# Performance work log

Hardware: AMD Instinct MI355X
Metric: run time of the kernel (lower is better)

## Reference

```python
import math
import jax, jax.numpy as jnp
from jax import lax
import numpy as np

D_MODEL = 1024
BATCH = 2
SEQ = 16384
DEPTH = 1
DEC_BATCH = 32
DEC_SEQ = 16
PAST_LEN = 4096

CHUNK = 64
A_HEADS = 8
A_HEAD_DIM = 64
A_WIDTH = A_HEADS * A_HEAD_DIM
A_PREV_CHUNKS = 8
A_WINDOW = (A_PREV_CHUNKS + 1) * CHUNK
A_REL_MAX = 2 * CHUNK
B_HEADS = 4
B_HEAD_DIM = 64
B_VDIM = 2 * B_HEAD_DIM
B_WIDTH = B_HEADS * B_VDIM
M_TOKENS = 256
M_HEADS = 4
M_HEAD_DIM = D_MODEL // M_HEADS
D_FF = 2816
N_BRANCH = 2
IN_COLS = 3 * A_WIDTH + 3 * B_WIDTH
IN_SPLITS = [A_WIDTH, 2 * A_WIDTH, 3 * A_WIDTH, 3 * A_WIDTH + B_WIDTH, 3 * A_WIDTH + 2 * B_WIDTH]
Q_BLOCK = 128
N_NORMS = 9
NORM_EPS = 1e-6
NEG_INF = -1e30


def rmsnorm(x, g):
    x32 = x.astype(jnp.float32)
    y = x32 * lax.rsqrt(jnp.mean(x32 * x32, axis=-1, keepdims=True) + NORM_EPS)
    return (y * g.astype(jnp.float32)).astype(x.dtype)


def swiglu(x, w_up, w_down):
    gate, up = jnp.split(x @ w_up, 2, axis=-1)
    return (jax.nn.silu(gate) * up) @ w_down


def alibi_slopes():
    return jnp.asarray(2.0 ** (-8.0 * np.arange(1, B_HEADS + 1) / B_HEADS), dtype=jnp.float32)


def band_attend(q, k, v, pos_q, pos_k, rel_bias):
    cq = pos_q[:, None] // CHUNK
    ck = pos_k[None, :] // CHUNK
    ok = (pos_k[None, :] >= 0) & (ck <= cq) & (ck >= cq - A_PREV_CHUNKS)
    rel = jnp.clip(pos_q[:, None] - pos_k[None, :], -A_REL_MAX, A_REL_MAX) + A_REL_MAX
    bias = rel_bias.astype(jnp.float32)[:, rel]
    s = jnp.einsum('nqhd,nkhd->nhqk', q, k).astype(jnp.float32) * (A_HEAD_DIM ** -0.5) + bias
    p = jax.nn.softmax(jnp.where(ok, s, NEG_INF), axis=-1).astype(v.dtype)
    return jnp.einsum('nhqk,nkhd->nqhd', p, v)


def band_attn_prompt(q, k, v, rel_bias):
    n, s_len = q.shape[:2]
    nc = s_len // CHUNK
    pad = A_PREV_CHUNKS * CHUNK
    kp = jnp.pad(k, ((0, 0), (pad, 0), (0, 0), (0, 0)))
    vp = jnp.pad(v, ((0, 0), (pad, 0), (0, 0), (0, 0)))
    qc = q.reshape(n, nc, CHUNK, A_HEADS, A_HEAD_DIM).swapaxes(0, 1)

    def one_chunk(args):
        c, qi = args
        kb = lax.dynamic_slice_in_dim(kp, c * CHUNK, A_WINDOW, axis=1)
        vb = lax.dynamic_slice_in_dim(vp, c * CHUNK, A_WINDOW, axis=1)
        pos_q = c * CHUNK + jnp.arange(CHUNK, dtype=jnp.int32)
        pos_k = (c - A_PREV_CHUNKS) * CHUNK + jnp.arange(A_WINDOW, dtype=jnp.int32)
        return band_attend(qi, kb, vb, pos_q, pos_k, rel_bias)

    o = lax.map(one_chunk, (jnp.arange(nc, dtype=jnp.int32), qc))
    return o.swapaxes(0, 1).reshape(n, s_len, A_HEADS, A_HEAD_DIM)


def diff_attend(q, k, v, pos_q, pos_k, lam, subln_g, lam_init):
    ok = (pos_k[None, :] // CHUNK) <= (pos_q[:, None] // CHUNK)
    dist = jnp.abs(pos_q[:, None] - pos_k[None, :]).astype(jnp.float32)
    bias = -alibi_slopes()[:, None, None] * dist
    s = jnp.einsum('nqhcd,nkhcd->nhcqk', q, k).astype(jnp.float32) * (B_HEAD_DIM ** -0.5) + bias[:, None]
    p = jax.nn.softmax(jnp.where(ok, s, NEG_INF), axis=-1)
    w = (p[:, :, 0] - lam * p[:, :, 1]).astype(v.dtype)
    o = jnp.einsum('nhqk,nkhe->nqhe', w, v)
    return rmsnorm(o, subln_g) * (1.0 - lam_init)


def diff_attn_prompt(q, k, v, lam, subln_g, lam_init):
    n, s_len = q.shape[:2]
    nb = s_len // Q_BLOCK
    pos_k = jnp.arange(s_len, dtype=jnp.int32)
    qb = q.reshape(n, nb, Q_BLOCK, B_HEADS, 2, B_HEAD_DIM).swapaxes(0, 1)

    def one_block(args):
        i, qi = args
        pos_q = i * Q_BLOCK + jnp.arange(Q_BLOCK, dtype=jnp.int32)
        return diff_attend(qi, k, v, pos_q, pos_k, lam, subln_g, lam_init)

    o = lax.map(one_block, (jnp.arange(nb, dtype=jnp.int32), qb))
    return o.swapaxes(0, 1).reshape(n, s_len, B_HEADS, B_VDIM)


def mem_kv(mem, g, w_mkv):
    n, m, _ = mem.shape
    k, v = jnp.split(rmsnorm(mem, g) @ w_mkv, 2, axis=-1)
    return k.reshape(n, m, M_HEADS, M_HEAD_DIM), v.reshape(n, m, M_HEADS, M_HEAD_DIM)


def mem_attend(xn, mk, mv, w_mq, w_mo):
    n, t, _ = xn.shape
    q = (xn @ w_mq).reshape(n, t, M_HEADS, M_HEAD_DIM)
    s = jnp.einsum('nqhd,nkhd->nhqk', q, mk).astype(jnp.float32) * (M_HEAD_DIM ** -0.5)
    p = jax.nn.softmax(s, axis=-1).astype(mv.dtype)
    o = jnp.einsum('nhqk,nkhd->nqhd', p, mv).reshape(n, t, D_MODEL)
    return o @ w_mo


def pre_mixer(x, g, up1, down1, w_in, w_gate, b_gate):
    h = x + 0.5 * rmsnorm(swiglu(rmsnorm(x, g[0]), up1, down1), g[1])
    u = rmsnorm(h, g[2])
    n, t, _ = u.shape
    qa, ka, va, qb, kb, vb = jnp.split(u @ w_in, IN_SPLITS, axis=-1)
    qa = qa.reshape(n, t, A_HEADS, A_HEAD_DIM)
    ka = ka.reshape(n, t, A_HEADS, A_HEAD_DIM)
    va = va.reshape(n, t, A_HEADS, A_HEAD_DIM)
    qb = qb.reshape(n, t, B_HEADS, 2, B_HEAD_DIM)
    kb = kb.reshape(n, t, B_HEADS, 2, B_HEAD_DIM)
    vb = vb.reshape(n, t, B_HEADS, B_VDIM)
    gates = jax.nn.sigmoid((u @ w_gate + b_gate).astype(jnp.float32)).astype(u.dtype)
    gates = gates.reshape(n, t, N_BRANCH, D_MODEL)
    return h, gates, qa, ka, va, qb, kb, vb


def post_mixer(h, ya, yb, gates, mk, mv, g, w_br_a, w_br_b, w_out, w_mq, w_mo, up2, down2):
    n, t, _ = h.shape
    merged = (gates[:, :, 0] * (ya.reshape(n, t, A_WIDTH) @ w_br_a)
              + gates[:, :, 1] * (yb.reshape(n, t, B_WIDTH) @ w_br_b))
    h = h + rmsnorm(merged @ w_out, g[3])
    h = h + rmsnorm(mem_attend(rmsnorm(h, g[4]), mk, mv, w_mq, w_mo), g[5])
    return h + 0.5 * rmsnorm(swiglu(rmsnorm(h, g[7]), up2, down2), g[8])


def _normal(k, shape, scale):
    return jax.random.normal(k, shape, jnp.float32) * scale


def setup_inputs(seed: int = 0) -> dict:
    key = jax.random.key(seed)
    ks = jax.random.split(key, 32)
    la = min(A_WINDOW, PAST_LEN)
    d_in = D_MODEL ** -0.5
    return {
        'x_prompt': _normal(ks[0], (BATCH, SEQ, D_MODEL), 1.0),
        'x_sample': _normal(ks[1], (DEC_BATCH, DEC_SEQ, D_MODEL), 1.0),
        'cache_a_k': _normal(ks[2], (DEPTH, DEC_BATCH, la, A_HEADS, A_HEAD_DIM), 1.0),
        'cache_a_v': _normal(ks[3], (DEPTH, DEC_BATCH, la, A_HEADS, A_HEAD_DIM), 1.0),
        'cache_b_k': _normal(ks[4], (DEPTH, DEC_BATCH, PAST_LEN, B_HEADS, 2, B_HEAD_DIM), 1.0),
        'cache_b_v': _normal(ks[5], (DEPTH, DEC_BATCH, PAST_LEN, B_HEADS, B_VDIM), 1.0),
        'cache_mem_k': _normal(ks[6], (DEPTH, DEC_BATCH, M_TOKENS, M_HEADS, M_HEAD_DIM), 1.0),
        'cache_mem_v': _normal(ks[7], (DEPTH, DEC_BATCH, M_TOKENS, M_HEADS, M_HEAD_DIM), 1.0),
        'mem_prompt': _normal(ks[8], (BATCH, M_TOKENS, D_MODEL), 1.0),
        'w_in': _normal(ks[9], (DEPTH, D_MODEL, IN_COLS), d_in),
        'w_gate': _normal(ks[10], (DEPTH, D_MODEL, N_BRANCH * D_MODEL), d_in),
        'b_gate': _normal(ks[11], (DEPTH, N_BRANCH * D_MODEL), 0.1),
        'rel_bias': _normal(ks[12], (DEPTH, A_HEADS, 2 * A_REL_MAX + 1), 0.5),
        'lam_qk': _normal(ks[13], (DEPTH, 4, B_HEAD_DIM), 0.1),
        'subln_g': 1.0 + _normal(ks[14], (DEPTH, B_VDIM), 0.05),
        'w_br_a': _normal(ks[15], (DEPTH, A_WIDTH, D_MODEL), A_WIDTH ** -0.5),
        'w_br_b': _normal(ks[16], (DEPTH, B_WIDTH, D_MODEL), B_WIDTH ** -0.5),
        'w_out': _normal(ks[17], (DEPTH, D_MODEL, D_MODEL), d_in),
        'w_mq': _normal(ks[18], (DEPTH, D_MODEL, D_MODEL), d_in),
        'w_mkv': _normal(ks[19], (DEPTH, D_MODEL, 2 * D_MODEL), d_in),
        'w_mo': _normal(ks[20], (DEPTH, D_MODEL, D_MODEL), d_in),
        'norm_g': 1.0 + _normal(ks[21], (DEPTH, N_NORMS, D_MODEL), 0.05),
        'ffn1_up': _normal(ks[22], (DEPTH, D_MODEL, 2 * D_FF), d_in),
        'ffn1_down': _normal(ks[23], (DEPTH, D_FF, D_MODEL), D_FF ** -0.5),
        'ffn2_up': _normal(ks[24], (DEPTH, D_MODEL, 2 * D_FF), d_in),
        'ffn2_down': _normal(ks[25], (DEPTH, D_FF, D_MODEL), D_FF ** -0.5),
    }


def reference(x_prompt, x_sample, cache_a_k, cache_a_v, cache_b_k, cache_b_v, cache_mem_k, cache_mem_v,
              mem_prompt, w_in, w_gate, b_gate, rel_bias, lam_qk, subln_g, w_br_a, w_br_b, w_out,
              w_mq, w_mkv, w_mo, norm_g, ffn1_up, ffn1_down, ffn2_up, ffn2_down):
    s_len = x_prompt.shape[1]
    t_len = x_sample.shape[1]
    past = cache_b_k.shape[2]
    l_a = cache_a_k.shape[2]
    keep_a = min(A_WINDOW, s_len)
    pos_q_s = past + jnp.arange(t_len, dtype=jnp.int32)
    pos_k_sa = jnp.concatenate([past - l_a + jnp.arange(l_a, dtype=jnp.int32), pos_q_s])
    pos_k_sb = jnp.arange(past + t_len, dtype=jnp.int32)

    xp, xs = x_prompt, x_sample
    ak_p, av_p, bk_p, bv_p, mk_p, mv_p = [], [], [], [], [], []
    ak_s, av_s, bk_s, bv_s = [], [], [], []
    for l in range(DEPTH):
        g = norm_g[l]
        lam_init = 0.8 - 0.6 * math.exp(-0.3 * l)
        lq = lam_qk[l].astype(jnp.float32)
        lam = jnp.exp(jnp.sum(lq[0] * lq[1])) - jnp.exp(jnp.sum(lq[2] * lq[3])) + lam_init

        h, gates, qa, ka, va, qb, kb, vb = pre_mixer(xp, g, ffn1_up[l], ffn1_down[l], w_in[l], w_gate[l], b_gate[l])
        ya = band_attn_prompt(qa, ka, va, rel_bias[l])
        yb = diff_attn_prompt(qb, kb, vb, lam, subln_g[l], lam_init)
        mk, mv = mem_kv(mem_prompt, g[6], w_mkv[l])
        xp = post_mixer(h, ya, yb, gates, mk, mv, g, w_br_a[l], w_br_b[l], w_out[l], w_mq[l], w_mo[l],
                        ffn2_up[l], ffn2_down[l])
        ak_p.append(ka[:, s_len - keep_a:])
        av_p.append(va[:, s_len - keep_a:])
        bk_p.append(kb)
        bv_p.append(vb)
        mk_p.append(mk)
        mv_p.append(mv)

        h, gates, qa, ka, va, qb, kb, vb = pre_mixer(xs, g, ffn1_up[l], ffn1_down[l], w_in[l], w_gate[l], b_gate[l])
        ka_all = jnp.concatenate([cache_a_k[l], ka], axis=1)
        va_all = jnp.concatenate([cache_a_v[l], va], axis=1)
        ya = band_attend(qa, ka_all, va_all, pos_q_s, pos_k_sa, rel_bias[l])
        kb_all = jnp.concatenate([cache_b_k[l], kb], axis=1)
        vb_all = jnp.concatenate([cache_b_v[l], vb], axis=1)
        yb = diff_attend(qb, kb_all, vb_all, pos_q_s, pos_k_sb, lam, subln_g[l], lam_init)
        xs = post_mixer(h, ya, yb, gates, cache_mem_k[l], cache_mem_v[l], g, w_br_a[l], w_br_b[l], w_out[l],
                        w_mq[l], w_mo[l], ffn2_up[l], ffn2_down[l])
        ak_s.append(ka_all[:, ka_all.shape[1] - l_a:])
        av_s.append(va_all[:, va_all.shape[1] - l_a:])
        bk_s.append(kb)
        bv_s.append(vb)

# ... rest of the reference not shown
```

## Files before the change

kernel.hip:

```cpp
#include <hip/hip_runtime.h>
#include <hip/hip_cooperative_groups.h>
#include <cstdio>
#include <cstdint>
namespace cg = cooperative_groups;
#ifndef MK_MULTI
#define MK_MULTI 0
#endif
namespace pg8 {
#define PG8_LAS __attribute__((address_space(3)))
typedef unsigned short bf16_t;
typedef short bf16x8 __attribute__((ext_vector_type(8)));
typedef float f32x4 __attribute__((ext_vector_type(4)));
typedef unsigned u32x4 __attribute__((ext_vector_type(4)));
constexpr int BM = 256, BK = 64, HALF = 128, HTB = HALF * BK * 2  , STAGE_BYTES = 8 * HTB, NXCD = 8, WGM = 8;

__host__ __device__ __forceinline__ int lds_byte(int r, int c) { const int st = (r >> 4) * 2 + (c >> 5), rr = r & 15, cc = c & 31, ob = rr * 64 + cc * 2; return st * 1024 + (ob ^ (((ob >> 9) & 1) << 5)); }
__host__ __device__ __forceinline__ void stage_rc(int b, int& R, int& C) { const int st = b / 1024, sb = b % 1024, swz = sb ^ (((sb >> 9) & 1) << 5); R = (st >> 1) * 16 + swz / 64; C = (st & 1) * 32 + (swz % 64) / 2; }
__host__ __device__ __forceinline__ int perm32(int rho) { const int n = rho >> 4, i = rho & 15; return 8 * (i >> 2) + 4 * n + (i & 3); }

struct Unit { int pm, pn; };
struct Gemm { const bf16_t* A; const bf16_t* Bt; int M, N, K; };

struct StaticOrder {
    int nM, nN, nwg, G, c;
// ... 257 lines not shown
struct EpiInGate {
    static constexpr bool PERM = true, AFTER_DRAIN = false; bf16_t* QKV; bf16_t* G; const float* bg; float* out; bf16_t* VTA; bf16_t* VTB;
    __device__ __forceinline__ void operator()(AccRef acc, const pg8::Unit& u, int wr, int wc, int fr, int fq) const {
        const int region = u.pn >> 1;
        EPI_ROWS_BEGIN
            const bool samp = row >= MP;
#pragma unroll
            for (int bj = 0; bj < 2; ++bj) { const int col = u.pn * 256 + bj * 128 + wc * 32 + 8 * fq; EPI_V8(bj);
                if (u.pn < 12) {
                    const int cc = col - region * 512; float* p = nullptr;
                    if (region != 2 && region != 5) *(u32x4*)(QKV + (size_t)row * NIN + col) = pack8(v);
                    else if (!samp) { const u32x4 w8 = pack8(v); bf16_t* vt = (region == 2 ? VTA : VTB) + ((size_t)((row >> 14) * 512 + cc) * SEQ + (row & (SEQ - 1)));
                        vt[0 * (size_t)SEQ] = (bf16_t)(w8.x & 0xffffu); vt[1 * (size_t)SEQ] = (bf16_t)(w8.x >> 16); vt[2 * (size_t)SEQ] = (bf16_t)(w8.y & 0xffffu); vt[3 * (size_t)SEQ] = (bf16_t)(w8.y >> 16);
                        vt[4 * (size_t)SEQ] = (bf16_t)(w8.z & 0xffffu); vt[5 * (size_t)SEQ] = (bf16_t)(w8.z >> 16); vt[6 * (size_t)SEQ] = (bf16_t)(w8.w & 0xffffu); vt[7 * (size_t)SEQ] = (bf16_t)(w8.w >> 16); }
                    if (region == 1 || region == 2) {
                        if (!samp) { const int n = row >> 14, t = row & (SEQ - 1); if (t >= SEQ - LA) p = out + (region == 1 ? O_AKP : O_AVP) + ((size_t)(n * LA + t - (SEQ - LA)) * 512 + cc); }
                        else { const int rs = row - MP, n = rs >> 4, t = rs & 15; p = out + (region == 1 ? O_AKS : O_AVS) + ((size_t)(n * LA + (LA - DS) + t) * 512 + cc); }
                    } else if (region == 4 || region == 5) {
                        p = samp ? out + (region == 4 ? O_BKS : O_BVS) + ((size_t)(row - MP) * 512 + cc) : out + (region == 4 ? O_BKP : O_BVP) + ((size_t)row * 512 + cc);
                    }
                    if (p) { *(f32x4*)p = acc[ai][bj][m][0]; *(f32x4*)(p + 4) = acc[ai][bj][m][1]; }
                } else {
                    const int gc = col - NIN; const f32x4 b0 = *(const f32x4*)(bg + gc), b1 = *(const f32x4*)(bg + gc + 4);
                    float o[8];
#pragma unroll
                    for (int i = 0; i < 8; ++i) { const float z = v[i] + (i < 4 ? b0[i & 3] : b1[i & 3]); o[i] = __builtin_amdgcn_rcpf(1.0f + __builtin_amdgcn_exp2f(-z * LOG2E)); }
                    *(u32x4*)(G + (size_t)row * NGATE + gc) = pack8(o);
                }
            }
        EPI_ROWS_END
    }
};

__device__ __forceinline__ unsigned f2bf(float f) { unsigned u = __builtin_bit_cast(unsigned, f); return (u + 0x7fffu + ((u >> 16) & 1u)) >> 16; }
__device__ __forceinline__ unsigned pk2(float lo, float hi) { return f2bf(lo) | (f2bf(hi) << 16); }
__device__ __forceinline__ int up_row(int n) { return n < DFF ? ((n >> 7) << 8) + (n & 127) : ((((n - DFF) >> 7) << 8) + 128 + ((n - DFF) & 127)); }
template <bool UP> __device__ __forceinline__ void transpose_item(const float* W, int K, int N, bf16_t* WT, int row_off, LAS float* scr, int item, int lane) {
    const int nblk = N / 32, kb = item / nblk, nb = item % nblk, k0 = 64 * kb, n0 = 32 * nb;
#pragma unroll 8
    for (int i = 0; i < 32; ++i) { const int kk = 2 * i + (lane >> 5); scr[kk * 33 + (lane & 31)] = W[(size_t)(k0 + kk) * N + n0 + (lane & 31)]; }
    asm volatile("s_waitcnt lgkmcnt(0)" ::: "memory");
    const int c = lane & 7;
    const int r0 = UP ? up_row(n0) : row_off + n0;
#pragma unroll
    for (int j = 0; j < 4; ++j) { const int n = (lane >> 3) + 8 * j; const LAS float* s = scr + (8 * c) * 33 + n;
        u32x4 o; o.x = pk2(s[0 * 33], s[1 * 33]); o.y = pk2(s[2 * 33], s[3 * 33]); o.z = pk2(s[4 * 33], s[5 * 33]); o.w = pk2(s[6 * 33], s[7 * 33]);
        *(u32x4*)(WT + (size_t)(r0 + n) * K + k0 + 8 * c) = o; }
    asm volatile("s_waitcnt lgkmcnt(0)" ::: "memory");
}
__device__ __forceinline__ void rms_row_to_bf16(const float* xrow, const float* g, bf16_t* orow, int lane) {
    const f32x4* xr = (const f32x4*)xrow + lane; const f32x4* gr = (const f32x4*)g + lane;
    f32x4 v[4]; float s = 0.f;
#pragma unroll
    for (int j = 0; j < 4; ++j) { v[j] = xr[64 * j]; s += (v[j].x * v[j].x + v[j].y * v[j].y) + (v[j].z * v[j].z + v[j].w * v[j].w); }
    const float rstd = 1.0f / sqrtf(wave_sum(s) * (1.f / DM) + EPS);
    u32x2* o8 = (u32x2*)orow + lane;
#pragma unroll
    for (int j = 0; j < 4; ++j) { const f32x4 gg = gr[64 * j]; u32x2 w; w.x = cvt_pk_bf16(v[j].x * rstd * gg.x, v[j].y * rstd * gg.y); w.y = cvt_pk_bf16(v[j].z * rstd * gg.z, v[j].w * rstd * gg.w); o8[64 * j] = w; }
}
template <bool FINAL> __device__ __forceinline__ void res_row(const float* base, const float* d, const float* gres, float coef, float* outp, const float* gnorm, bf16_t* xn, int lane) {
    const f32x4* br = (const f32x4*)base + lane; const f32x4* dr = (const f32x4*)d + lane; const f32x4* gr = (const f32x4*)gres + lane;
    f32x4 dv[4], hv[4]; float s = 0.f;
#pragma unroll
    for (int j = 0; j < 4; ++j) { dv[j] = dr[64 * j]; hv[j] = br[64 * j]; s += (dv[j].x * dv[j].x + dv[j].y * dv[j].y) + (dv[j].z * dv[j].z + dv[j].w * dv[j].w); }
    const float rs = coef / sqrtf(wave_sum(s) * (1.f / DM) + EPS);
    float s2 = 0.f;
#pragma unroll
    for (int j = 0; j < 4; ++j) { const f32x4 gg = gr[64 * j]; hv[j] = hv[j] + dv[j] * gg * rs; s2 += (hv[j].x * hv[j].x + hv[j].y * hv[j].y) + (hv[j].z * hv[j].z + hv[j].w * hv[j].w);
        ((f32x4*)outp + lane)[64 * j] = hv[j]; }
    if (!FINAL) {
        const float rstd = 1.0f / sqrtf(wave_sum(s2) * (1.f / DM) + EPS);
        const f32x4* gn = (const f32x4*)gnorm + lane; u32x2* o8 = (u32x2*)xn + lane;
#pragma unroll
        for (int j = 0; j < 4; ++j) { const f32x4 gg = gn[64 * j]; u32x2 w; w.x = cvt_pk_bf16(hv[j].x * rstd * gg.x, hv[j].y * rstd * gg.y); w.y = cvt_pk_bf16(hv[j].z * rstd * gg.z, hv[j].w * rstd * gg.w); o8[64 * j] = w; }
    }
}

struct AUnit {
    const bf16_t* Q; int ldq; int nq; int qpos0;
    const void* K0; const void* V0; int ld0; int nt0;
    const void* K1; const void* V1; int ld1; int n1; int ldv1;
    int kpos0, tb, te, nkeys, head;
    bf16_t* O; int ldo;
};
template <bool F32> struct Piece;
template <> struct Piece<true> { f32x4 a, b; };
template <> struct Piece<false> { u32x4 a; };
__device__ __forceinline__ void piece_load(Piece<true>& p, const void* base, size_t eoff) { const float* s = (const float*)base + eoff; p.a = *(const f32x4*)s; p.b = *(const f32x4*)(s + 4); }
__device__ __forceinline__ void piece_load(Piece<false>& p, const void* base, size_t eoff) { p.a = *(const u32x4*)((const bf16_t*)base + eoff); }
__device__ __forceinline__ u32x4 piece_bf16(const Piece<true>& p) { u32x4 w; w.x = cvt_pk_bf16(p.a[0], p.a[1]); w.y = cvt_pk_bf16(p.a[2], p.a[3]); w.z = cvt_pk_bf16(p.b[0], p.b[1]); w.w = cvt_pk_bf16(p.b[2], p.b[3]); return w; }
__device__ __forceinline__ u32x4 piece_bf16(const Piece<false>& p) { return p.a; }

template <int MODE, bool F32>
__device__ __forceinline__ void attn_unit(LAS unsigned char* lds, const AUnit& u, const float lam, const float* __restrict__ relb, const float* __restrict__ subg) {
    constexpr bool VT = (MODE != 2) && !F32;
    constexpr int DQK = (MODE == 2) ? 256 : 64, KW = (MODE == 2) ? 256 : 128, DV = (MODE == 0) ? 64 : 128, VW = (MODE == 2) ? 256 : 128;
    constexpr int KSTRB = KW * 2 + 16, VSTRB = 136, VOFFB = 64 * KSTRB, STAGE = VOFFB + VW * VSTRB;
    constexpr int NKP = KW / 64, NVP = VW / 64, NDB = DV / 32;
    constexpr float SCL = ((MODE == 2) ? 0.0625f : 0.125f) * LOG2E, THR = 8.0f;
    const int tid = threadIdx.x, lane = tid & 63, wid = __builtin_amdgcn_readfirstlane(tid >> 6), r32 = lane & 31, hi = lane >> 5;
    const int qg = wid >> 1, s = wid & 1;
    const int koff = (KW == 2 * DQK) ? s * DQK : 0, voff = (VW == 2 * DV) ? s * DV : 0;
    const bool active = (qg * 32 < u.nq);
    const int qrow = qg * 32 + r32, qrow_c = qrow < u.nq ? qrow : u.nq - 1;
    const bf16_t* qp = u.Q + (size_t)qrow_c * u.ldq + ((MODE == 2) ? 0 : s * 64) + hi * 8;
    bf16x8 qf[4];
    if (MODE != 2 && !F32) {
// ... 158 lines not shown
            for (int db = 0; db < NDB; ++db)
#pragma unroll
                for (int r = 0; r < 16; ++r) X[(db * 16 + r) * 64] = o[db][r] * linv;
        }
        __syncthreads();
        if (s == 0 && active) {
            float ss = 0.f;
#pragma unroll
            for (int db = 0; db < NDB; ++db)
#pragma unroll
                for (int r = 0; r < 16; ++r) { const float v = o[db][r] * linv - lam * X[(db * 16 + r) * 64]; o[db][r] = v; ss += v * v; }
            ss += __shfl_xor(ss, 32);
            const float rstd = 0.8f / sqrtf(ss * (1.0f / 128.0f) + EPS);
            if (qrow < u.nq) {
                bf16_t* op = u.O + (size_t)qrow * u.ldo + 4 * hi;
#pragma unroll
                for (int db = 0; db < NDB; ++db)
#pragma unroll
                    for (int g = 0; g < 4; ++g) { const f32x4 sg = *(const f32x4*)(subg + db * 32 + 8 * g + 4 * hi);
                        u32x2 w; w.x = cvt_pk_bf16(o[db][4 * g] * rstd * sg[0], o[db][4 * g + 1] * rstd * sg[1]); w.y = cvt_pk_bf16(o[db][4 * g + 2] * rstd * sg[2], o[db][4 * g + 3] * rstd * sg[3]);
                        *(u32x2*)(op + db * 32 + 8 * g) = w; }
            }
        }
    }
}

__global__ void __launch_bounds__(512, 2) fwd_kernel(Args args) {
    extern __shared__ __attribute__((aligned(16))) unsigned char lds_raw[];
    LAS unsigned char* lds = (LAS unsigned char*)lds_raw;
    cg::grid_group grid = cg::this_grid();
    const int tid = threadIdx.x, lane = tid & 63, wave = __builtin_amdgcn_readfirstlane(tid >> 6);
    const int G = gridDim.x, bx = blockIdx.x;
    const int gw = bx * 8 + wave, NGW = G * 8;
    unsigned char* ws = args.ws; float* out = args.out;
    unsigned* ctl = (unsigned*)(ws + WS_CTL);
#define x_p (args.in[0])
#define x_s (args.in[1])
#define cak (args.in[2])
#define cav (args.in[3])
#define cbk (args.in[4])
#define cbv (args.in[5])
#define cmk (args.in[6])
#define cmv (args.in[7])
#define memp (args.in[8])
#define b_gate (args.in[11])
#define rel_bias (args.in[12])
#define lam_qk (args.in[13])
#define subln (args.in[14])
#define ng (args.in[21])
#define W_UP1 ((bf16_t*)(ws + WS_UP1))
#define W_DN1 ((bf16_t*)(ws + WS_DN1))
#define W_ING ((bf16_t*)(ws + WS_ING))
#define W_BRA ((bf16_t*)(ws + WS_BRA))
#define W_BRB ((bf16_t*)(ws + WS_BRB))
#define W_OUT ((bf16_t*)(ws + WS_OUT))
#define W_MQ ((bf16_t*)(ws + WS_MQ))
#define W_MKV ((bf16_t*)(ws + WS_MKV))
#define W_MO ((bf16_t*)(ws + WS_MO))
#define W_UP2 ((bf16_t*)(ws + WS_UP2))
#define W_DN2 ((bf16_t*)(ws + WS_DN2))
#define MKB ((bf16_t*)(ws + WS_MKB))
#define MEMN ((bf16_t*)(ws + WS_MEMN))
#define XN ((bf16_t*)(ws + WS_XN))
#define ACT ((bf16_t*)(ws + WS_ACT))
#define DF ((float*)(ws + WS_DF))
#define H ((float*)(ws + WS_H))
#define QKV ((bf16_t*)(ws + WS_QKV))
#define GATES ((bf16_t*)(ws + WS_GATES))
#define YA ((bf16_t*)(ws + WS_YA))
#define YB ((bf16_t*)(ws + WS_YB))
#define MKS ((bf16_t*)(ws + WS_MKS))
#define QM QKV
#define OM ACT
#define VTA ACT
#define VTB (ACT + (size_t)NB * 512 * SEQ)
    const int lo = args.ph_lo, hi_ph = args.ph_hi;
#ifndef PH_MASK
#define PH_MASK 0xffffffffu
#endif
#define IN(k) ((((PH_MASK) >> (k)) & 1u) && lo <= (k) && (k) < hi_ph)
#define SEAM(k) do { if (IN(k) && IN((k) + 1)) grid.sync(); } while (0)
#define GEMM_PHASE(EPI, e, Aptr, Bptr, Mrows, Ncols, Kdim, cidx) do { pg8::Gemm g_{(const pg8::bf16_t*)(Aptr), (const pg8::bf16_t*)(Bptr), (Mrows), (Ncols), (Kdim)}; pg8::StaticOrder S_; S_.init((Mrows), (Ncols), G, (cidx)); \
        pg8::gemm_phase<EPI, pg8::StaticOrder, true, true>(lds, g_, S_, e); } while (0)

    if (IN(0)) {
        if (bx == 0 && tid < 64) ctl[tid] = 0u;
        LAS float* scr = (LAS float*)(lds + wave * 16384);
        constexpr int I_UP = 16 * (NUP / 32), I_DN = (DFF / 64) * 32, I_IN = 16 * (NIN / 32), I_GT = 16 * (NGATE / 32), I_BR = 8 * 32, I_SQ = 16 * 32, I_MKV = 16 * 64;
        constexpr int NITEMS = 2 * I_UP + 2 * I_DN + I_IN + I_GT + 2 * I_BR + 3 * I_SQ + I_MKV;
        for (int it = gw; it < NITEMS; it += NGW) {
            int r = it;
            if (r < I_UP) { transpose_item<true>(args.in[22], DM, NUP, W_UP1, 0, scr, r, lane); continue; } r -= I_UP;
            if (r < I_UP) { transpose_item<true>(args.in[24], DM, NUP, W_UP2, 0, scr, r, lane); continue; } r -= I_UP;
            if (r < I_DN) { transpose_item<false>(args.in[23], DFF, DM, W_DN1, 0, scr, r, lane); continue; } r -= I_DN;
            if (r < I_DN) { transpose_item<false>(args.in[25], DFF, DM, W_DN2, 0, scr, r, lane); continue; } r -= I_DN;
            if (r < I_IN) { transpose_item<false>(args.in[9], DM, NIN, W_ING, 0, scr, r, lane); continue; } r -= I_IN;
            if (r < I_GT) { transpose_item<false>(args.in[10], DM, NGATE, W_ING, NIN, scr, r, lane); continue; } r -= I_GT;
            if (r < I_BR) { transpose_item<false>(args.in[15], 512, DM, W_BRA, 0, scr, r, lane); continue; } r -= I_BR;
            if (r < I_BR) { transpose_item<false>(args.in[16], 512, DM, W_BRB, 0, scr, r, lane); continue; } r -= I_BR;
            if (r < I_SQ) { transpose_item<false>(args.in[17], DM, DM, W_OUT, 0, scr, r, lane); continue; } r -= I_SQ;
            if (r < I_SQ) { transpose_item<false>(args.in[18], DM, DM, W_MQ, 0, scr, r, lane); continue; } r -= I_SQ;
            if (r < I_SQ) { transpose_item<false>(args.in[20], DM, DM, W_MO, 0, scr, r, lane); continue; } r -= I_SQ;
            transpose_item<false>(args.in[19], DM, 2 * DM, W_MKV, 0, scr, r, lane);
        }
        for (int m = gw; m < MT + NB * MEMT; m += NGW) {
            if (m < MP) rms_row_to_bf16(x_p + (size_t)m * DM, ng, XN + (size_t)m * DM, lane);
            else if (m < MT) rms_row_to_bf16(x_s + (size_t)(m - MP) * DM, ng, XN + (size_t)m * DM, lane);
            else rms_row_to_bf16(memp + (size_t)(m - MT) * DM, ng + 6 * DM, MEMN + (size_t)(m - MT) * DM, lane);
        }
        for (int r = gw; r < 2 * DB * MEMT; r += NGW) {
            const int which = r / (DB * MEMT), rr = r % (DB * MEMT);
            const f32x4* src = (const f32x4*)((which ? cmv : cmk) + (size_t)rr * DM) + lane; u32x2* dst = (u32x2*)(MKS + (size_t)rr * 2048 + which * DM) + lane;
#pragma unroll
            for (int j = 0; j < 4; ++j) { const f32x4 v = src[64 * j]; u32x2 w; w.x = cvt_pk_bf16(v.x, v.y); w.y = cvt_pk_bf16(v.z, v.w); dst[64 * j] = w; }
        }
        for (int r = gw; r < 2 * DB * (LA - DS); r += NGW) {
            const int which = r / (DB * (LA - DS)), rr = r % (DB * (LA - DS)), n = rr / (LA - DS), j = rr % (LA - DS);
            const f32x4* src = (const f32x4*)((which ? cav : cak) + ((size_t)n * LA + j + DS) * 512) + lane;
            f32x4* dst = (f32x4*)(out + (which ? O_AVS : O_AKS) + ((size_t)n * LA + j) * 512) + lane;
            dst[0] = src[0]; dst[64] = src[64];
        }
    }
    SEAM(0);
    if (IN(1)) {
        { EpiSwiglu e{ACT}; GEMM_PHASE(EpiSwiglu, e, XN, W_UP1, MT, NUP, DM, bx); }
        { EpiMemKV e{out, MKB}; GEMM_PHASE(EpiMemKV, e, MEMN, W_MKV, NB * MEMT, 2 * DM, DM, G - 1 - bx); }
    }
    SEAM(1);
    if (IN(2)) { EpiF32 e{DF, DM}; GEMM_PHASE(EpiF32, e, ACT, W_DN1, MT, DM, DFF, bx); }
    SEAM(2);
    if (IN(3)) {
        for (int m = gw; m < MT; m += NGW) res_row<false>(m < MP ? x_p + (size_t)m * DM : x_s + (size_t)(m - MP) * DM, DF + (size_t)m * DM, ng + 1 * DM, 0.5f, H + (size_t)m * DM, ng + 2 * DM, XN + (size_t)m * DM, lane);
    }
    SEAM(3);
    if (IN(4)) { EpiInGate e{QKV, GATES, b_gate, out, VTA, VTB}; GEMM_PHASE(EpiInGate, e, XN, W_ING, MT, NING, DM, bx); }
    SEAM(4);
    if (IN(5)) {
        float lam;
        { const float a = lam_qk[lane] * lam_qk[64 + lane], b = lam_qk[128 + lane] * lam_qk[192 + lane]; lam = expf(wave_sum(a)) - expf(wave_sum(b)) + 0.2f; }
        constexpr int N_SD = DB * 4, N_SB = DB * 4, N_PD = NB * 4 * 128, N_PB = NB * 4 * 128;
        volatile LAS unsigned* qw = (volatile LAS unsigned*)(lds + LDS_QW);
#ifndef REP5
#define REP5 1
#endif
        for (int rep = 0; rep < REP5; ++rep) {
        for (;;) {
            __syncthreads();
            if (tid == 0) qw[0] = atomicAdd(&ctl[4 + 2 * rep], 1u);
            __syncthreads();
            const int idx = __builtin_amdgcn_readfirstlane((int)qw[0]);
            if (idx >= N_SD + N_SB) break;
            AUnit u;
            if (idx < N_SD) {
                const int n = idx >> 2, h = idx & 3; const size_t row0 = MP + (size_t)n * DS;
                u.Q = QKV + row0 * NIN + 1536 + h * 128; u.ldq = NIN; u.nq = DS; u.qpos0 = PAST;
                u.K0 = cbk + (size_t)n * PAST * 512 + h * 128; u.V0 = cbv + (size_t)n * PAST * 512 + h * 128; u.ld0 = 512; u.nt0 = PAST / 64;
                u.K1 = out + O_BKS + (size_t)n * DS * 512 + h * 128; u.V1 = out + O_BVS + (size_t)n * DS * 512 + h * 128; u.ld1 = 512; u.ldv1 = 0; u.n1 = DS;
                u.kpos0 = 0; u.tb = 0; u.te = PAST / 64 + 1; u.nkeys = PAST + DS; u.head = h; u.O = YB + row0 * 512 + h * 128; u.ldo = 512;
                attn_unit<1, true>(lds, u, lam, rel_bias, subln);
            } else {
                const int j = idx - N_SD, n = j >> 2, hp = j & 3; const size_t row0 = MP + (size_t)n * DS;
                u.Q = QKV + row0 * NIN + hp * 128; u.ldq = NIN; u.nq = DS; u.qpos0 = PAST;
                u.K0 = cak + (size_t)n * LA * 512 + hp * 128; u.V0 = cav + (size_t)n * LA * 512 + hp * 128; u.ld0 = 512; u.nt0 = LA / 64;
                u.K1 = out + O_AKS + ((size_t)n * LA + (LA - DS)) * 512 + hp * 128; u.V1 = out + O_AVS + ((size_t)n * LA + (LA - DS)) * 512 + hp * 128; u.ld1 = 512; u.ldv1 = 0; u.n1 = DS;
                u.kpos0 = PAST - LA; u.tb = 1; u.te = LA / 64 + 1; u.nkeys = LA + DS; u.head = 2 * hp; u.O = YA + row0 * 512 + hp * 128; u.ldo = 512;
                attn_unit<0, true>(lds, u, lam, rel_bias, subln);
            }
        }
        for (;;) {
            __syncthreads();
            if (tid == 0) qw[0] = atomicAdd(&ctl[5 + 2 * rep], 1u);
            __syncthreads();
            const int idx = __builtin_amdgcn_readfirstlane((int)qw[0]);
            if (idx >= N_PD + N_PB) break;
            AUnit u;
            if (idx < N_PD) {
                const int j = idx, qb = 127 - (j >> 3), n = (j >> 2) & 1, h = j & 3; const size_t row0 = (size_t)n * SEQ + 128 * qb;
                u.Q = QKV + row0 * NIN + 1536 + h * 128; u.ldq = NIN; u.nq = 128; u.qpos0 = 128 * qb;
                u.K0 = nullptr; u.V0 = nullptr; u.ld0 = 0; u.nt0 = 0;
                u.K1 = QKV + (size_t)n * SEQ * NIN + 2048 + h * 128; u.V1 = VTB + ((size_t)n * 512 + h * 128) * SEQ; u.ld1 = NIN; u.ldv1 = SEQ; u.n1 = 0x7fffffff;
                u.kpos0 = 0; u.tb = 0; u.te = 2 * qb + 2; u.nkeys = 0x7fffffff; u.head = h; u.O = YB + row0 * 512 + h * 128; u.ldo = 512;
                attn_unit<1, false>(lds, u, lam, rel_bias, subln);
            } else {
                const int j = idx - N_PD, qb = 127 - (j >> 3), n = (j >> 2) & 1, hp = j & 3; const size_t row0 = (size_t)n * SEQ + 128 * qb;
                u.Q = QKV + row0 * NIN + hp * 128; u.ldq = NIN; u.nq = 128; u.qpos0 = 128 * qb;
                u.K0 = nullptr; u.V0 = nullptr; u.ld0 = 0; u.nt0 = 0;
                u.K1 = QKV + (size_t)n * SEQ * NIN + 512 + hp * 128; u.V1 = VTA + ((size_t)n * 512 + hp * 128) * SEQ; u.ld1 = NIN; u.ldv1 = SEQ; u.n1 = 0x7fffffff;
                u.kpos0 = 0; u.tb = (2 * qb - 8 > 0) ? 2 * qb - 8 : 0; u.te = 2 * qb + 2; u.nkeys = 0x7fffffff; u.head = 2 * hp; u.O = YA + row0 * 512 + hp * 128; u.ldo = 512;
                attn_unit<0, false>(lds, u, lam, rel_bias, subln);
            }
        }
        }
    }
    SEAM(5);
    if (IN(6)) { EpiBrA e{GATES, DF}; GEMM_PHASE(EpiBrA, e, YA, W_BRA, MT, DM, 512, bx); }
    SEAM(6);
    if (IN(7)) { EpiBrB e{GATES, DF, XN}; GEMM_PHASE(EpiBrB, e, YB, W_BRB, MT, DM, 512, bx); }
    SEAM(7);
    if (IN(8)) { EpiF32 e{DF, DM}; GEMM_PHASE(EpiF32, e, XN, W_OUT, MT, DM, DM, bx); }
    SEAM(8);
    if (IN(9)) { for (int m = gw; m < MT; m += NGW) res_row<false>(H + (size_t)m * DM, DF + (size_t)m * DM, ng + 3 * DM, 1.0f, H + (size_t)m * DM, ng + 4 * DM, XN + (size_t)m * DM, lane); }
    SEAM(9);
    if (IN(10)) { EpiBf16 e{QM, DM}; GEMM_PHASE(EpiBf16, e, XN, W_MQ, MT, DM, DM, bx); }
    SEAM(10);
    if (IN(11)) {
        constexpr int N_S = DB * 4, N_P = NB * 4 * 128, N_ALL = N_S + N_P;
        volatile LAS unsigned* qw = (volatile LAS unsigned*)(lds + LDS_QW);
        for (;;) {
            __syncthreads();
            if (tid == 0) qw[0] = atomicAdd(&ctl[1], 1u);
            __syncthreads();
            const int idx = __builtin_amdgcn_readfirstlane((int)qw[0]);
            if (idx >= N_ALL) break;
            AUnit u; u.ldv1 = 0; u.qpos0 = 0; u.kpos0 = 0; u.tb = 0; u.te = MEMT / 64; u.nkeys = 0x7fffffff; u.ldq = DM; u.ldo = DM;
            if (idx < N_S) {
                const int n = idx >> 2, h = idx & 3; const size_t row0 = MP + (size_t)n * DS;
                u.Q = QM + row0 * DM + h * 256; u.nq = DS; u.head = h;
                u.K0 = nullptr; u.V0 = nullptr; u.ld0 = 0; u.nt0 = 0;
                u.K1 = MKS + (size_t)n * MEMT * 2048 + h * 256; u.V1 = MKS + (size_t)n * MEMT * 2048 + DM + h * 256; u.ld1 = 2048; u.n1 = 0x7fffffff; u.O = OM + row0 * DM + h * 256;
                attn_unit<2, false>(lds, u, 0.f, rel_bias, subln);
            } else {
                const int j = idx - N_S, qb = j >> 3, n = (j >> 2) & 1, h = j & 3; const size_t row0 = (size_t)n * SEQ + 128 * qb;
                u.Q = QM + row0 * DM + h * 256; u.nq = 128; u.head = h;
                u.K0 = nullptr; u.V0 = nullptr; u.ld0 = 0; u.nt0 = 0;
                u.K1 = MKB + (size_t)n * MEMT * 2048 + h * 256; u.V1 = MKB + (size_t)n * MEMT * 2048 + DM + h * 256; u.ld1 = 2048; u.n1 = 0x7fffffff; u.O = OM + row0 * DM + h * 256;
                attn_unit<2, false>(lds, u, 0.f, rel_bias, subln);
            }
        }
    }
    SEAM(11);
    if (IN(12)) { EpiF32 e{DF, DM}; GEMM_PHASE(EpiF32, e, OM, W_MO, MT, DM, DM, bx); }
    SEAM(12);
    if (IN(13)) { for (int m = gw; m < MT; m += NGW) res_row<false>(H + (size_t)m * DM, DF + (size_t)m * DM, ng + 5 * DM, 1.0f, H + (size_t)m * DM, ng + 7 * DM, XN + (size_t)m * DM, lane); }
    SEAM(13);
    if (IN(14)) { EpiSwiglu e{ACT}; GEMM_PHASE(EpiSwiglu, e, XN, W_UP2, MT, NUP, DM, bx); }
    SEAM(14);
    if (IN(15)) { EpiF32 e{DF, DM}; GEMM_PHASE(EpiF32, e, ACT, W_DN2, MT, DM, DFF, bx); }
    SEAM(15);
    if (IN(16)) { for (int m = gw; m < MT; m += NGW) res_row<true>(H + (size_t)m * DM, DF + (size_t)m * DM, ng + 8 * DM, 0.5f, out + O_YP + (size_t)m * DM, nullptr, nullptr, lane); }
#undef IN
#undef SEAM
#undef GEMM_PHASE
}
constexpr int N_PHASES = 17;

extern "C" void kernel_launch(void* const* d_in, const int* in_sizes, int n_in, void* d_out, int out_size, void* d_ws, size_t ws_size, hipStream_t stream) {
    static int grid = 0;
    if (grid == 0) {
        if (n_in != 26 || (size_t)out_size != O_END || ws_size < WS_END) { fprintf(stderr, "kernel_launch: unexpected shapes: n_in %d out %d (want %zu) ws %zu (want %zu)\n", n_in, out_size, (size_t)O_END, ws_size, (size_t)WS_END); grid = -1; return; }
        int dev = 0, cus = 0, per_cu = 0;
        hipGetDevice(&dev); hipDeviceGetAttribute(&cus, hipDeviceAttributeMultiprocessorCount, dev);
        if (hipFuncSetAttribute((const void*)fwd_kernel, hipFuncAttributeMaxDynamicSharedMemorySize, LDS_BYTES) != hipSuccess) { fprintf(stderr, "kernel_launch: hipFuncSetAttribute failed\n"); grid = -1; return; }
        if (hipOccupancyMaxActiveBlocksPerMultiprocessor(&per_cu, (const void*)fwd_kernel, 512, LDS_BYTES) != hipSuccess || per_cu < 1) { fprintf(stderr, "kernel_launch: occupancy query says %d\n", per_cu); per_cu = 1; }
        (void)hipGetLastError();
        grid = cus * 1;
        if (grid <= 0) grid = 256;
    }
    if (grid < 0) return;
    (void)hipMemsetAsync((char*)d_ws + WS_CTL, 0, 4096, stream);
    Args a{};
    for (int i = 0; i < 26; ++i) a.in[i] = (const float*)d_in[i];
    a.out = (float*)d_out; a.ws = (unsigned char*)d_ws;
#if MK_MULTI
    for (int p = 0; p < N_PHASES; ++p) { a.ph_lo = p; a.ph_hi = p + 1; hipLaunchKernelGGL(fwd_kernel, dim3(grid), dim3(512), LDS_BYTES, stream, a); }
#else
    a.ph_lo = 0; a.ph_hi = N_PHASES;
    void* kargs[] = {&a};
    hipError_t e = hipLaunchCooperativeKernel((const void*)fwd_kernel, dim3(grid), dim3(512), kargs, LDS_BYTES, stream);
    if (e != hipSuccess) fprintf(stderr, "kernel_launch: cooperative launch failed: %s (grid %d)\n", hipGetErrorString(e), grid);
#endif
}
```

Baseline: 4.314 ms.

## Split-K small GEMM for decode rows and store residual stream in bf16

Adds a split-K MFMA small_gemm that reduces across 8 waves through LDS and uses it for the decode (sample) rows of every projection. The big tiled GEMM phases now cover only the prompt rows (MP), so the small decode rows no longer pad out 256-row tiles. The residual stream H and the delta buffer DF are also changed from fp32 to bf16 to cut memory traffic, at the cost of lower accuracy in the residual accumulation. Mem K/V projection for the prompt now also goes through small_gemm.

Result: faster. 4.177 ms (-3.2%).

```diff
diff --git a/kernel.hip b/kernel.hip
--- a/kernel.hip
+++ b/kernel.hip
@@ -313,6 +313,61 @@
     }
 };
 
+template <int K, class F> __device__ __forceinline__ void small_gemm(LAS unsigned char* lds, const bf16_t* A, const bf16_t* Bt, int ntn, bool swiglu, int t0, int G, int wave, int lane, const F& f) {
+    constexpr int KS = K / 8;
+    static_assert(KS % 16 == 0, "K slice");
+    const int r32 = lane & 31, hi = lane >> 5;
+    LAS float* P = (LAS float*)lds;
+    for (int wt = t0; wt < 16 * ntn; wt += G) {
+        const int tm = wt & 15, tn = wt >> 4;
+        const int brow0 = swiglu ? (tn >> 2) * 256 + (tn & 3) * 32 : tn * 64, brow1 = brow0 + (swiglu ? 128 : 32);
+        const int ccol = swiglu ? (tn >> 2) * 128 + (tn & 3) * 32 : tn * 64;
+        const bf16_t* ap = A + (size_t)(tm * 32 + r32) * K + wave * KS + hi * 8; const bf16_t* b0 = Bt + (size_t)(brow0 + r32) * K + wave * KS + hi * 8; const bf16_t* b1 = Bt + (size_t)(brow1 + r32) * K + wave * KS + hi * 8;
+        f32x16 acc0, acc1;
+#pragma unroll
+        for (int r = 0; r < 16; ++r) { acc0[r] = 0.f; acc1[r] = 0.f; }
+#pragma unroll 8
+        for (int k = 0; k < KS; k += 16) { const bf16x8 a = *(const bf16x8*)(ap + k), x0 = *(const bf16x8*)(b0 + k), x1 = *(const bf16x8*)(b1 + k);
+            acc0 = __builtin_amdgcn_mfma_f32_32x32x16_bf16(x0, a, acc0, 0, 0, 0); acc1 = __builtin_amdgcn_mfma_f32_32x32x16_bf16(x1, a, acc1, 0, 0, 0); }
+#pragma unroll
+        for (int r = 0; r < 16; ++r) { P[(wave * 32 + r) * 64 + lane] = acc0[r]; P[(wave * 32 + 16 + r) * 64 + lane] = acc1[r]; }
+        __syncthreads();
+        if (wave < 4) { const int g = wave; f32x4 a = {0.f, 0.f, 0.f, 0.f}, b = {0.f, 0.f, 0.f, 0.f};
+#pragma unroll
+            for (int w = 0; w < 8; ++w)
+#pragma unroll
+                for (int i = 0; i < 4; ++i) { a[i] += P[(w * 32 + 4 * g + i) * 64 + lane]; b[i] += P[(w * 32 + 16 + 4 * g + i) * 64 + lane]; }
+            f(tm * 32 + r32, ccol + 8 * g + 4 * hi, a, b); }
+        __syncthreads();
+    }
+}
+__device__ __forceinline__ u32x2 pack4(f32x4 v) { u32x2 w; w.x = cvt_pk_bf16(v.x, v.y); w.y = cvt_pk_bf16(v.z, v.w); return w; }
+__device__ __forceinline__ f32x4 unpack4(u32x2 w) { return (f32x4){bf_lo(w.x), bf_hi(w.x), bf_lo(w.y), bf_hi(w.y)}; }
+__device__ __forceinline__ float sigm(float z) { return __builtin_amdgcn_rcpf(1.0f + __builtin_amdgcn_exp2f(-z * LOG2E)); }
+struct SSwiglu { bf16_t* O;
+    __device__ __forceinline__ void operator()(int row, int col, f32x4 g, f32x4 up) const { f32x4 o; o.x = g.x * sigm(g.x) * up.x; o.y = g.y * sigm(g.y) * up.y; o.z = g.z * sigm(g.z) * up.z; o.w = g.w * sigm(g.w) * up.w;
+        *(u32x2*)(O + (size_t)row * DFF + col) = pack4(o); } };
+struct SBf16 { bf16_t* O; int ldc;
+    __device__ __forceinline__ void operator()(int row, int col, f32x4 a, f32x4 b) const { bf16_t* p = O + (size_t)row * ldc + col; *(u32x2*)p = pack4(a); *(u32x2*)(p + 32) = pack4(b); } };
+struct SBrA { const bf16_t* G; float* T;
+    __device__ __forceinline__ void operator()(int row, int col, f32x4 a, f32x4 b) const { const bf16_t* g = G + (size_t)row * NGATE + col; float* t = T + (size_t)row * DM + col;
+        *(f32x4*)t = a * unpack4(*(const u32x2*)g); *(f32x4*)(t + 32) = b * unpack4(*(const u32x2*)(g + 32)); } };
+struct SBrB { const bf16_t* G; const float* T; bf16_t* O;
+    __device__ __forceinline__ void operator()(int row, int col, f32x4 a, f32x4 b) const { const bf16_t* g = G + (size_t)row * NGATE + DM + col; const float* t = T + (size_t)row * DM + col; bf16_t* o = O + (size_t)row * DM + col;
+        *(u32x2*)o = pack4(*(const f32x4*)t + a * unpack4(*(const u32x2*)g)); *(u32x2*)(o + 32) = pack4(*(const f32x4*)(t + 32) + b * unpack4(*(const u32x2*)(g + 32))); } };
+struct SMemKV { float* out; bf16_t* MK;
+    __device__ __forceinline__ void one(int row, int col, f32x4 v) const { *(f32x4*)(out + (col < DM ? O_MKP + (size_t)row * DM + col : O_MVP + (size_t)row * DM + (col - DM))) = v; *(u32x2*)(MK + (size_t)row * 2048 + col) = pack4(v); }
+    __device__ __forceinline__ void operator()(int row, int col, f32x4 a, f32x4 b) const { one(row, col, a); one(row, col + 32, b); } };
+struct SInGate { bf16_t* Q; bf16_t* G; const float* bg; float* out;
+    __device__ __forceinline__ void one(int row, int col, f32x4 v) const {
+        if (col < NIN) { const int region = col >> 9, cc = col & 511, n = row >> 4, t = row & 15;
+            if (region != 2 && region != 5) *(u32x2*)(Q + (size_t)row * NIN + col) = pack4(v);
+            if (region == 1 || region == 2) *(f32x4*)(out + (region == 1 ? O_AKS : O_AVS) + ((size_t)(n * LA + (LA - DS) + t) * 512 + cc)) = v;
+            else if (region == 4 || region == 5) *(f32x4*)(out + (region == 4 ? O_BKS : O_BVS) + ((size_t)row * 512 + cc)) = v;
+        } else { const int gc = col - NIN; const f32x4 b = *(const f32x4*)(bg + gc); f32x4 o; o.x = sigm(v.x + b.x); o.y = sigm(v.y + b.y); o.z = sigm(v.z + b.z); o.w = sigm(v.w + b.w);
+            *(u32x2*)(G + (size_t)row * NGATE + gc) = pack4(o); } }
+    __device__ __forceinline__ void operator()(int row, int col, f32x4 a, f32x4 b) const { one(row, col, a); one(row, col + 32, b); } };
+
 __device__ __forceinline__ unsigned f2bf(float f) { unsigned u = __builtin_bit_cast(unsigned, f); return (u + 0x7fffu + ((u >> 16) & 1u)) >> 16; }
 __device__ __forceinline__ unsigned pk2(float lo, float hi) { return f2bf(lo) | (f2bf(hi) << 16); }
 __device__ __forceinline__ int up_row(int n) { return n < DFF ? ((n >> 7) << 8) + (n & 127) : ((((n - DFF) >> 7) << 8) + 128 + ((n - DFF) & 127)); }
@@ -339,21 +394,24 @@
 #pragma unroll
     for (int j = 0; j < 4; ++j) { const f32x4 gg = gr[64 * j]; u32x2 w; w.x = cvt_pk_bf16(v[j].x * rstd * gg.x, v[j].y * rstd * gg.y); w.y = cvt_pk_bf16(v[j].z * rstd * gg.z, v[j].w * rstd * gg.w); o8[64 * j] = w; }
 }
-template <bool FINAL> __device__ __forceinline__ void res_row(const float* base, const float* d, const float* gres, float coef, float* outp, const float* gnorm, bf16_t* xn, int lane) {
-    const f32x4* br = (const f32x4*)base + lane; const f32x4* dr = (const f32x4*)d + lane; const f32x4* gr = (const f32x4*)gres + lane;
+__device__ __forceinline__ f32x4 ld_bf4(const bf16_t* row, int lane, int j) { const u32x2 w = ((const u32x2*)row + lane)[64 * j]; return (f32x4){bf_lo(w.x), bf_hi(w.x), bf_lo(w.y), bf_hi(w.y)}; }
+__device__ __forceinline__ void st_bf4(bf16_t* row, int lane, int j, f32x4 v) { u32x2 w; w.x = cvt_pk_bf16(v.x, v.y); w.y = cvt_pk_bf16(v.z, v.w); ((u32x2*)row + lane)[64 * j] = w; }
+template <bool BASE_F32, bool FINAL> __device__ __forceinline__ void res_row(const void* base, const bf16_t* d, const float* gres, float coef, float* outp, bf16_t* hout, const float* gnorm, bf16_t* xn, int lane) {
+    const f32x4* gr = (const f32x4*)gres + lane;
     f32x4 dv[4], hv[4]; float s = 0.f;
 #pragma unroll
-    for (int j = 0; j < 4; ++j) { dv[j] = dr[64 * j]; hv[j] = br[64 * j]; s += (dv[j].x * dv[j].x + dv[j].y * dv[j].y) + (dv[j].z * dv[j].z + dv[j].w * dv[j].w); }
+    for (int j = 0; j < 4; ++j) { dv[j] = ld_bf4(d, lane, j); hv[j] = BASE_F32 ? ((const f32x4*)base + lane)[64 * j] : ld_bf4((const bf16_t*)base, lane, j);
+        s += (dv[j].x * dv[j].x + dv[j].y * dv[j].y) + (dv[j].z * dv[j].z + dv[j].w * dv[j].w); }
     const float rs = coef / sqrtf(wave_sum(s) * (1.f / DM) + EPS);
     float s2 = 0.f;
 #pragma unroll
     for (int j = 0; j < 4; ++j) { const f32x4 gg = gr[64 * j]; hv[j] = hv[j] + dv[j] * gg * rs; s2 += (hv[j].x * hv[j].x + hv[j].y * hv[j].y) + (hv[j].z * hv[j].z + hv[j].w * hv[j].w);
-        ((f32x4*)outp + lane)[64 * j] = hv[j]; }
+        if (FINAL) ((f32x4*)outp + lane)[64 * j] = hv[j]; else st_bf4(hout, lane, j, hv[j]); }
     if (!FINAL) {
         const float rstd = 1.0f / sqrtf(wave_sum(s2) * (1.f / DM) + EPS);
-        const f32x4* gn = (const f32x4*)gnorm + lane; u32x2* o8 = (u32x2*)xn + lane;
-#pragma unroll
-        for (int j = 0; j < 4; ++j) { const f32x4 gg = gn[64 * j]; u32x2 w; w.x = cvt_pk_bf16(hv[j].x * rstd * gg.x, hv[j].y * rstd * gg.y); w.y = cvt_pk_bf16(hv[j].z * rstd * gg.z, hv[j].w * rstd * gg.w); o8[64 * j] = w; }
+        const f32x4* gn = (const f32x4*)gnorm + lane;
+#pragma unroll
+        for (int j = 0; j < 4; ++j) { const f32x4 gg = gn[64 * j]; st_bf4(xn, lane, j, hv[j] * gg * rstd); }
     }
 }
 
@@ -578,6 +636,7 @@
     const int tid = threadIdx.x, lane = tid & 63, wave = __builtin_amdgcn_readfirstlane(tid >> 6);
     const int G = gridDim.x, bx = blockIdx.x;
     const int gw = bx * 8 + wave, NGW = G * 8;
+    const int sw0 = wave * G + bx;
     unsigned char* ws = args.ws; float* out = args.out;
     unsigned* ctl = (unsigned*)(ws + WS_CTL);
 #define x_p (args.in[0])
@@ -610,7 +669,8 @@
 #define XN ((bf16_t*)(ws + WS_XN))
 #define ACT ((bf16_t*)(ws + WS_ACT))
 #define DF ((float*)(ws + WS_DF))
-#define H ((float*)(ws + WS_H))
+#define H ((bf16_t*)(ws + WS_H))
+#define DFB ((bf16_t*)(ws + WS_DF))
 #define QKV ((bf16_t*)(ws + WS_QKV))
 #define GATES ((bf16_t*)(ws + WS_GATES))
 #define YA ((bf16_t*)(ws + WS_YA))
@@ -669,17 +729,20 @@
     }
     SEAM(0);
     if (IN(1)) {
-        { EpiSwiglu e{ACT}; GEMM_PHASE(EpiSwiglu, e, XN, W_UP1, MT, NUP, DM, bx); }
-        { EpiMemKV e{out, MKB}; GEMM_PHASE(EpiMemKV, e, MEMN, W_MKV, NB * MEMT, 2 * DM, DM, G - 1 - bx); }
+        { SSwiglu f{ACT + (size_t)MP * DFF}; small_gemm<DM>(lds, XN + (size_t)MP * DM, W_UP1, NUP / 64, true, bx, G, wave, lane, f); }
+        { SMemKV f{out, MKB}; small_gemm<DM>(lds, MEMN, W_MKV, 2 * DM / 64, false, (bx + G / 2) % G, G, wave, lane, f);   }
+        { EpiSwiglu e{ACT}; GEMM_PHASE(EpiSwiglu, e, XN, W_UP1, MP, NUP, DM, bx); }
     }
     SEAM(1);
-    if (IN(2)) { EpiF32 e{DF, DM}; GEMM_PHASE(EpiF32, e, ACT, W_DN1, MT, DM, DFF, bx); }
+    if (IN(2)) { { SBf16 f{DFB + (size_t)MP * DM, DM}; small_gemm<DFF>(lds, ACT + (size_t)MP * DFF, W_DN1, DM / 64, false, bx, G, wave, lane, f); }
+        EpiBf16 e{DFB, DM}; GEMM_PHASE(EpiBf16, e, ACT, W_DN1, MP, DM, DFF, bx); }
     SEAM(2);
     if (IN(3)) {
-        for (int m = gw; m < MT; m += NGW) res_row<false>(m < MP ? x_p + (size_t)m * DM : x_s + (size_t)(m - MP) * DM, DF + (size_t)m * DM, ng + 1 * DM, 0.5f, H + (size_t)m * DM, ng + 2 * DM, XN + (size_t)m * DM, lane);
+        for (int m = gw; m < MT; m += NGW) res_row<true, false>(m < MP ? x_p + (size_t)m * DM : x_s + (size_t)(m - MP) * DM, DFB + (size_t)m * DM, ng + 1 * DM, 0.5f, nullptr, H + (size_t)m * DM, ng + 2 * DM, XN + (size_t)m * DM, lane);
     }
     SEAM(3);
-    if (IN(4)) { EpiInGate e{QKV, GATES, b_gate, out, VTA, VTB}; GEMM_PHASE(EpiInGate, e, XN, W_ING, MT, NING, DM, bx); }
+    if (IN(4)) { { SInGate f{QKV + (size_t)MP * NIN, GATES + (size_t)MP * NGATE, b_gate, out}; small_gemm<DM>(lds, XN + (size_t)MP * DM, W_ING, NING / 64, false, bx, G, wave, lane, f); }
+        EpiInGate e{QKV, GATES, b_gate, out, VTA, VTB}; GEMM_PHASE(EpiInGate, e, XN, W_ING, MP, NING, DM, bx); }
     SEAM(4);
     if (IN(5)) {
         float lam;
@@ -739,15 +802,19 @@
         }
     }
     SEAM(5);
-    if (IN(6)) { EpiBrA e{GATES, DF}; GEMM_PHASE(EpiBrA, e, YA, W_BRA, MT, DM, 512, bx); }
+    if (IN(6)) { { SBrA f{GATES + (size_t)MP * NGATE, DF + (size_t)MP * DM}; small_gemm<512>(lds, YA + (size_t)MP * 512, W_BRA, DM / 64, false, bx, G, wave, lane, f); }
+        EpiBrA e{GATES, DF}; GEMM_PHASE(EpiBrA, e, YA, W_BRA, MP, DM, 512, bx); }
     SEAM(6);
-    if (IN(7)) { EpiBrB e{GATES, DF, XN}; GEMM_PHASE(EpiBrB, e, YB, W_BRB, MT, DM, 512, bx); }
+    if (IN(7)) { { SBrB f{GATES + (size_t)MP * NGATE, DF + (size_t)MP * DM, XN + (size_t)MP * DM}; small_gemm<512>(lds, YB + (size_t)MP * 512, W_BRB, DM / 64, false, bx, G, wave, lane, f); }
+        EpiBrB e{GATES, DF, XN}; GEMM_PHASE(EpiBrB, e, YB, W_BRB, MP, DM, 512, bx); }
     SEAM(7);
-    if (IN(8)) { EpiF32 e{DF, DM}; GEMM_PHASE(EpiF32, e, XN, W_OUT, MT, DM, DM, bx); }
+    if (IN(8)) { { SBf16 f{DFB + (size_t)MP * DM, DM}; small_gemm<DM>(lds, XN + (size_t)MP * DM, W_OUT, DM / 64, false, bx, G, wave, lane, f); }
+        EpiBf16 e{DFB, DM}; GEMM_PHASE(EpiBf16, e, XN, W_OUT, MP, DM, DM, bx); }
     SEAM(8);
-    if (IN(9)) { for (int m = gw; m < MT; m += NGW) res_row<false>(H + (size_t)m * DM, DF + (size_t)m * DM, ng + 3 * DM, 1.0f, H + (size_t)m * DM, ng + 4 * DM, XN + (size_t)m * DM, lane); }
+    if (IN(9)) { for (int m = gw; m < MT; m += NGW) res_row<false, false>(H + (size_t)m * DM, DFB + (size_t)m * DM, ng + 3 * DM, 1.0f, nullptr, H + (size_t)m * DM, ng + 4 * DM, XN + (size_t)m * DM, lane); }
     SEAM(9);
-    if (IN(10)) { EpiBf16 e{QM, DM}; GEMM_PHASE(EpiBf16, e, XN, W_MQ, MT, DM, DM, bx); }
+    if (IN(10)) { { SBf16 f{QM + (size_t)MP * DM, DM}; small_gemm<DM>(lds, XN + (size_t)MP * DM, W_MQ, DM / 64, false, bx, G, wave, lane, f); }
+        EpiBf16 e{QM, DM}; GEMM_PHASE(EpiBf16, e, XN, W_MQ, MP, DM, DM, bx); }
     SEAM(10);
     if (IN(11)) {
         constexpr int N_S = DB * 4, N_P = NB * 4 * 128, N_ALL = N_S + N_P;
@@ -775,15 +842,18 @@
         }
     }
     SEAM(11);
-    if (IN(12)) { EpiF32 e{DF, DM}; GEMM_PHASE(EpiF32, e, OM, W_MO, MT, DM, DM, bx); }
+    if (IN(12)) { { SBf16 f{DFB + (size_t)MP * DM, DM}; small_gemm<DM>(lds, OM + (size_t)MP * DM, W_MO, DM / 64, false, bx, G, wave, lane, f); }
+        EpiBf16 e{DFB, DM}; GEMM_PHASE(EpiBf16, e, OM, W_MO, MP, DM, DM, bx); }
     SEAM(12);
-    if (IN(13)) { for (int m = gw; m < MT; m += NGW) res_row<false>(H + (size_t)m * DM, DF + (size_t)m * DM, ng + 5 * DM, 1.0f, H + (size_t)m * DM, ng + 7 * DM, XN + (size_t)m * DM, lane); }
+    if (IN(13)) { for (int m = gw; m < MT; m += NGW) res_row<false, false>(H + (size_t)m * DM, DFB + (size_t)m * DM, ng + 5 * DM, 1.0f, nullptr, H + (size_t)m * DM, ng + 7 * DM, XN + (size_t)m * DM, lane); }
     SEAM(13);
-    if (IN(14)) { EpiSwiglu e{ACT}; GEMM_PHASE(EpiSwiglu, e, XN, W_UP2, MT, NUP, DM, bx); }
+    if (IN(14)) { { SSwiglu f{ACT + (size_t)MP * DFF}; small_gemm<DM>(lds, XN + (size_t)MP * DM, W_UP2, NUP / 64, true, bx, G, wave, lane, f); }
+        EpiSwiglu e{ACT}; GEMM_PHASE(EpiSwiglu, e, XN, W_UP2, MP, NUP, DM, bx); }
     SEAM(14);
-    if (IN(15)) { EpiF32 e{DF, DM}; GEMM_PHASE(EpiF32, e, ACT, W_DN2, MT, DM, DFF, bx); }
+    if (IN(15)) { { SBf16 f{DFB + (size_t)MP * DM, DM}; small_gemm<DFF>(lds, ACT + (size_t)MP * DFF, W_DN2, DM / 64, false, bx, G, wave, lane, f); }
+        EpiBf16 e{DFB, DM}; GEMM_PHASE(EpiBf16, e, ACT, W_DN2, MP, DM, DFF, bx); }
     SEAM(15);
-    if (IN(16)) { for (int m = gw; m < MT; m += NGW) res_row<true>(H + (size_t)m * DM, DF + (size_t)m * DM, ng + 8 * DM, 0.5f, out + O_YP + (size_t)m * DM, nullptr, nullptr, lane); }
+    if (IN(16)) { for (int m = gw; m < MT; m += NGW) res_row<false, true>(H + (size_t)m * DM, DFB + (size_t)m * DM, ng + 8 * DM, 0.5f, out + O_YP + (size_t)m * DM, nullptr, nullptr, nullptr, lane); }
 #undef IN
 #undef SEAM
 #undef GEMM_PHASE
```
